# Kernel optimization log

Hardware: AMD Instinct MI355X
Metric: run time of the kernel (lower is better)

## Reference

```python
import math
import jax
import jax.numpy as jnp
from jax import lax

D_MODEL = 1024
BATCH = 8
SEQ = 2048
DEPTH = 4

GRID_W = 64
CTX_LEN = 256
N_MIXERS = 3
D_FF = 4 * D_MODEL
NORM_EPS = 1e-6
ROPE_BASE = 10000.0

A_HEADS = 8
A_DQK = D_MODEL // (2 * A_HEADS)
A_DV = D_MODEL // A_HEADS
A_CHUNK = 128
A_IN = 2 * A_HEADS * A_DQK + A_HEADS * A_DV + D_MODEL + 4 * A_HEADS

SWA_HEADS = 16
SWA_KV_HEADS = 4
SWA_DH = D_MODEL // SWA_HEADS
SWA_GROUP = SWA_HEADS // SWA_KV_HEADS
WINDOW = 128
SWA_BLOCK = WINDOW
SWA_IN = (SWA_HEADS + 2 * SWA_KV_HEADS) * SWA_DH

DIFF_HEADS = 8
DIFF_DH = D_MODEL // (2 * DIFF_HEADS)
DIFF_DV = 2 * DIFF_DH
DIFF_BLOCK = 128
DIFF_IN = 4 * DIFF_HEADS * DIFF_DH + DIFF_HEADS * DIFF_DV

N_MLSTM = (DEPTH + N_MIXERS - 1) // N_MIXERS
N_SWA = (DEPTH + N_MIXERS - 2) // N_MIXERS
N_DIFF = (DEPTH + N_MIXERS - 3) // N_MIXERS


F32 = jnp.float32


def _rms_norm(x, g):
    xf = x.astype(F32)
    y = xf * lax.rsqrt(jnp.mean(xf * xf, axis=-1, keepdims=True) + NORM_EPS)
    return (y * g.astype(F32)).astype(x.dtype)


def _modulate(x, shift, scale):
    return x * (1.0 + scale) + shift


def _sq_relu_mlp(u, w1, w2):
    return jnp.square(jax.nn.relu(u @ w1)) @ w2


def _axial_rope_tables(n_tok, head_dim):
    rows = n_tok // GRID_W
    row = jnp.repeat(jnp.arange(rows, dtype=jnp.int32), GRID_W).astype(F32)
    col = jnp.tile(jnp.arange(GRID_W, dtype=jnp.int32), rows).astype(F32)
    quarter = head_dim // 4
    inv = ROPE_BASE ** (-jnp.arange(quarter, dtype=F32) / quarter)
    ang = jnp.concatenate([row[:, None] * inv, col[:, None] * inv], axis=-1)
    return jnp.cos(ang), jnp.sin(ang)


def _apply_rope(x, cos, sin):
    half = x.shape[-1] // 2
    x1, x2 = x[..., :half], x[..., half:]
    cs = cos[:, None, :].astype(x.dtype)
    sn = sin[:, None, :].astype(x.dtype)
    return jnp.concatenate([x1 * cs - x2 * sn, x1 * sn + x2 * cs], axis=-1)


def _to_chunks(t):
    bsz, n, h = t.shape[:3]
    t = t.reshape((bsz, n // A_CHUNK, A_CHUNK, h) + t.shape[3:])
    return jnp.moveaxis(t, 3, 1)


def _from_chunks(t):
    t = jnp.moveaxis(t, 1, 3)
    return t.reshape((t.shape[0], t.shape[1] * t.shape[2]) + t.shape[3:])


def _mlstm_direction(q, k, v, log_i, log_f, state, need_out):
    k_c, v_c = _to_chunks(k), _to_chunks(v)
    li, lf = _to_chunks(log_i), _to_chunks(log_f)
    b = jnp.cumsum(lf, axis=-1)
    b_last = b[..., -1]
    a = b_last[..., None] - b + li
    g = jnp.max(a, axis=-1)
    w = jnp.exp(a - g[..., None])
    kv = jnp.einsum("bhcs,bhcsd,bhcse->bhcde", w, k_c, v_c)
    kn = jnp.einsum("bhcs,bhcsd->bhcd", w, k_c)

    def step(carry, xs):
        c_st, n_st, m_st = carry
        bl, gj, kvj, knj = xs
        m_new = jnp.maximum(bl + m_st, gj)
        decay = jnp.exp(bl + m_st - m_new)
        inject = jnp.exp(gj - m_new)
        c_new = decay[..., None, None] * c_st + inject[..., None, None] * kvj
        n_new = decay[..., None] * n_st + inject[..., None] * knj
        return (c_new, n_new, m_new), (c_st, n_st, m_st)

    xs = (jnp.moveaxis(b_last, 2, 0), jnp.moveaxis(g, 2, 0), jnp.moveaxis(kv, 2, 0), jnp.moveaxis(kn, 2, 0))
    final, starts = lax.scan(step, state, xs)
    if not need_out:
        return None, final
    c0 = jnp.moveaxis(starts[0], 0, 2)
    n0 = jnp.moveaxis(starts[1], 0, 2)
    m0 = jnp.moveaxis(starts[2], 0, 2)
    q_c = _to_chunks(q)
    L = q_c.shape[-2]
    d = b[..., :, None] - b[..., None, :] + li[..., None, :]
    d = jnp.where(jnp.tril(jnp.ones((L, L), dtype=bool)), d, -jnp.inf)
    inter = b + m0[..., None]
    m_t = jnp.maximum(jnp.max(d, axis=-1), inter)
    wq = jnp.exp(d - m_t[..., None]) * jnp.einsum("bhctd,bhcsd->bhcts", q_c, k_c)
    carry_w = jnp.exp(inter - m_t)
    num = jnp.einsum("bhcts,bhcse->bhcte", wq, v_c) + carry_w[..., None] * jnp.einsum("bhctd,bhcde->bhcte", q_c, c0)
    den = jnp.sum(wq, axis=-1) + carry_w * jnp.einsum("bhctd,bhcd->bhct", q_c, n0)
    h = num / jnp.maximum(jnp.abs(den), jnp.exp(-m_t))[..., None]
    return _from_chunks(h), final


def _mlstm_mixer(u_ctx, u_lat, w_in, gate_b, head_norm, w_out, need_ctx):
    qk = A_HEADS * A_DQK
    vd = A_HEADS * A_DV
    splits = [qk, 2 * qk, 2 * qk + vd, 2 * qk + vd + D_MODEL]

    def project(u):
        bsz, n = u.shape[:2]
        q, k, v, o, gates = jnp.split(u @ w_in, splits, axis=-1)
        q = q.astype(F32).reshape(bsz, n, A_HEADS, A_DQK)
        k = k.astype(F32).reshape(bsz, n, A_HEADS, A_DQK) * (A_DQK ** -0.5)
        v = v.astype(F32).reshape(bsz, n, A_HEADS, A_DV)
        gates = gates.astype(F32).reshape(bsz, n, 4, A_HEADS) + gate_b.astype(F32)
        fwd = (gates[:, :, 0], jax.nn.log_sigmoid(gates[:, :, 1]))
        bwd = (gates[:, :, 2], jax.nn.log_sigmoid(gates[:, :, 3]))
        return q, k, v, o, fwd, bwd

    def flip(t):
        return jnp.flip(t, axis=1)

    cq, ck, cv, co, cf, cb = project(u_ctx)
    lq, lk, lv, lo, lf, lb = project(u_lat)
    bsz = u_lat.shape[0]
    zero = (jnp.zeros((bsz, A_HEADS, A_DQK, A_DV), F32), jnp.zeros((bsz, A_HEADS, A_DQK), F32),
            jnp.zeros((bsz, A_HEADS), F32))
    hcf, st_f = _mlstm_direction(cq, ck, cv, cf[0], cf[1], zero, need_ctx)
    hcb, st_b = _mlstm_direction(flip(cq), flip(ck), flip(cv), flip(cb[0]), flip(cb[1]), zero, need_ctx)
    hlf, _ = _mlstm_direction(lq, lk, lv, lf[0], lf[1], st_f, True)
    hlb, _ = _mlstm_direction(flip(lq), flip(lk), flip(lv), flip(lb[0]), flip(lb[1]), st_b, True)

    def finish(hf, hb, o):
        hs = hf + flip(hb)
        hn = hs * lax.rsqrt(jnp.mean(hs * hs, axis=-1, keepdims=True) + NORM_EPS)
        hn = hn * head_norm.astype(F32).reshape(A_HEADS, A_DV)
        bsz_, n = hs.shape[:2]
        return (hn.reshape(bsz_, n, vd).astype(o.dtype) * jax.nn.sigmoid(o)) @ w_out

    y_lat = finish(hlf, hlb, lo)
    y_ctx = finish(hcf, hcb, co) if need_ctx else None
    return y_lat, y_ctx


def _swa_mixer(u_ctx, u_lat, w_in, sink, w_out, cos, sin, need_ctx):
    scale = SWA_DH ** -0.5
    sink_g = sink.astype(F32).reshape(SWA_KV_HEADS, SWA_GROUP)[:, :, None]

    def project(u):
        bsz, n = u.shape[:2]
        q, k, v = jnp.split(u @ w_in, [SWA_HEADS * SWA_DH, (SWA_HEADS + SWA_KV_HEADS) * SWA_DH], axis=-1)
        return (q.reshape(bsz, n, SWA_HEADS, SWA_DH), k.reshape(bsz, n, SWA_KV_HEADS, SWA_DH),
                v.reshape(bsz, n, SWA_KV_HEADS, SWA_DH))

    cq, ck, cv = project(u_ctx)
    lq, lk, lv = project(u_lat)
    lq = _apply_rope(lq, cos, sin)
    lk = _apply_rope(lk, cos, sin)
    bsz, n_tok = u_lat.shape[:2]
    nb = n_tok // SWA_BLOCK
    kp = jnp.pad(lk, ((0, 0), (SWA_BLOCK, SWA_BLOCK), (0, 0), (0, 0)))
    vp = jnp.pad(lv, ((0, 0), (SWA_BLOCK, SWA_BLOCK), (0, 0), (0, 0)))
    q_blocks = jnp.moveaxis(lq.reshape(bsz, nb, SWA_BLOCK, SWA_KV_HEADS, SWA_GROUP, SWA_DH), 1, 0)
    q_idx = jnp.arange(SWA_BLOCK)[:, None]
    k_idx = jnp.arange(3 * SWA_BLOCK)[None, :]
    rel = k_idx - SWA_BLOCK - q_idx

    def block(args):
        j, qb = args
        kb = lax.dynamic_slice_in_dim(kp, j * SWA_BLOCK, 3 * SWA_BLOCK, axis=1)
        vb = lax.dynamic_slice_in_dim(vp, j * SWA_BLOCK, 3 * SWA_BLOCK, axis=1)
        kpos = j * SWA_BLOCK - SWA_BLOCK + k_idx
        valid = (jnp.abs(rel) <= WINDOW) & (kpos >= 0) & (kpos < n_tok)
        s_lat = jnp.einsum("bqhgd,bkhd->bhgqk", qb, kb).astype(F32) * scale
        s_lat = jnp.where(valid, s_lat, -jnp.inf)
        s_ctx = jnp.einsum("bqhgd,bchd->bhgqc", qb, ck).astype(F32) * scale
        m = jnp.maximum(jnp.maximum(jnp.max(s_lat, -1), jnp.max(s_ctx, -1)), sink_g)
        p_lat = jnp.exp(s_lat - m[..., None])
        p_ctx = jnp.exp(s_ctx - m[..., None])
        den = jnp.sum(p_lat, -1) + jnp.sum(p_ctx, -1) + jnp.exp(sink_g - m)
        o = jnp.einsum("bhgqk,bkhd->bqhgd", p_lat, vb) + jnp.einsum("bhgqc,bchd->bqhgd", p_ctx, cv)
        return o / jnp.moveaxis(den, 3, 1)[..., None]

    o_lat = lax.map(block, (jnp.arange(nb), q_blocks))
    o_lat = jnp.moveaxis(o_lat, 0, 1).reshape(bsz, n_tok, SWA_HEADS * SWA_DH)
    y_lat = o_lat.astype(u_lat.dtype) @ w_out
    if not need_ctx:
        return y_lat, None
    n_ctx = u_ctx.shape[1]
    cqg = cq.reshape(bsz, n_ctx, SWA_KV_HEADS, SWA_GROUP, SWA_DH)
    s = jnp.einsum("bqhgd,bchd->bhgqc", cqg, ck).astype(F32) * scale
    m = jnp.maximum(jnp.max(s, -1), sink_g)
    p = jnp.exp(s - m[..., None])
    den = jnp.sum(p, -1) + jnp.exp(sink_g - m)
    o_ctx = jnp.einsum("bhgqc,bchd->bqhgd", p, cv) / jnp.moveaxis(den, 3, 1)[..., None]
    y_ctx = o_ctx.reshape(bsz, n_ctx, SWA_HEADS * SWA_DH).astype(u_ctx.dtype) @ w_out
    return y_lat, y_ctx


def _diff_mixer(u_ctx, u_lat, w_in, lam_q1, lam_k1, lam_q2, lam_k2, head_norm, w_out, cos, sin,
                layer_idx, need_ctx):
    scale = DIFF_DH ** -0.5
    lam_init = 0.8 - 0.6 * math.exp(-0.3 * layer_idx)
    lam = (jnp.exp(jnp.sum(lam_q1.astype(F32) * lam_k1.astype(F32)))
           - jnp.exp(jnp.sum(lam_q2.astype(F32) * lam_k2.astype(F32))) + lam_init)
    qk = 2 * DIFF_HEADS * DIFF_DH

    def project(u, rope):
        bsz, n = u.shape[:2]
        q, k, v = jnp.split(u @ w_in, [qk, 2 * qk], axis=-1)
        q = q.reshape(bsz, n, 2 * DIFF_HEADS, DIFF_DH)
        k = k.reshape(bsz, n, 2 * DIFF_HEADS, DIFF_DH)
        if rope:
            q = _apply_rope(q, cos, sin)
            k = _apply_rope(k, cos, sin)
        return (q.reshape(bsz, n, DIFF_HEADS, 2, DIFF_DH), k.reshape(bsz, n, DIFF_HEADS, 2, DIFF_DH),
                v.reshape(bsz, n, DIFF_HEADS, DIFF_DV))

    def finish(o, dtype):
        od = o[:, :, :, 0] - lam * o[:, :, :, 1]
# ... rest of the reference not shown
```

## Files before the change

kernel.hip:

```cpp
#include <hip/hip_runtime.h>
#include <hip/hip_cooperative_groups.h>
#include <cstdio>
#include <cstdint>
namespace cg = cooperative_groups;
namespace pg8 {
#define PG8_LAS __attribute__((address_space(3)))
typedef unsigned short bf16_t;
typedef short bf16x8 __attribute__((ext_vector_type(8)));
typedef float f32x4 __attribute__((ext_vector_type(4)));
typedef unsigned u32x4 __attribute__((ext_vector_type(4)));
constexpr int BM = 256, BK = 64, HALF = 128, HTB = HALF * BK * 2  , STAGE_BYTES = 8 * HTB, NXCD = 8, WGM = 8;

__host__ __device__ __forceinline__ int lds_byte(int r, int c) { const int st = (r >> 4) * 2 + (c >> 5), rr = r & 15, cc = c & 31, ob = rr * 64 + cc * 2; return st * 1024 + (ob ^ (((ob >> 9) & 1) << 5)); }
__host__ __device__ __forceinline__ void stage_rc(int b, int& R, int& C) { const int st = b / 1024, sb = b % 1024, swz = sb ^ (((sb >> 9) & 1) << 5); R = (st >> 1) * 16 + swz / 64; C = (st & 1) * 32 + (swz % 64) / 2; }
__host__ __device__ __forceinline__ int perm32(int rho) { const int n = rho >> 4, i = rho & 15; return 8 * (i >> 2) + 4 * n + (i & 3); }

struct Unit { int pm, pn, pk; };
struct Gemm { const bf16_t* A; const bf16_t* Bt; int M, N, K, ldk; };

struct StaticOrder {
    int nM, nN, nwg, G, c;
    __host__ __device__ void init(int M, int N, int G_, int c_) { nM = M / BM; nN = N / BM; nwg = nM * nN; G = G_; c = c_; }
    __host__ __device__ bool next(int i, Unit& u) const {
        const long L = (long)i * G + c; if (L >= nwg) return false;
// ... 164 lines not shown
DI float bflo(unsigned u) { return __uint_as_float(u << 16); }
DI float bfhi(unsigned u) { return __uint_as_float(u & 0xffff0000u); }
DI float bf1(unsigned short u) { return __uint_as_float(((unsigned)u) << 16); }
DI float wave_sum(float v) {
#pragma unroll
    for (int o = 1; o < 64; o <<= 1) v += __shfl_xor(v, o);
    return v;
}
DI int crow(int i, int h) { return (i & 3) + 8 * (i >> 2) + 4 * h; }
DI s16x4 vtr(const LAS char* p) { return __builtin_bit_cast(s16x4, __builtin_amdgcn_ds_read_tr16_b64_v4i16((LAS v4i16_t*)p)); }
DI bf16x8 cat8(s16x4 lo, s16x4 hi) { return __builtin_shufflevector(lo, hi, 0, 1, 2, 3, 4, 5, 6, 7); }
template <int S> DI bf16x8 packP(const f32x16& x) {
    u32x4 p; p.x = pk2(x[8 * S + 0], x[8 * S + 1]); p.y = pk2(x[8 * S + 2], x[8 * S + 3]); p.z = pk2(x[8 * S + 4], x[8 * S + 5]); p.w = pk2(x[8 * S + 6], x[8 * S + 7]);
    return __builtin_bit_cast(bf16x8, p);
}
#define LDS_WAIT() asm volatile("s_waitcnt lgkmcnt(0)" ::: "memory")

struct EpiQKV {
    static constexpr bool PERM = true, AFTER_DRAIN = false;
    bf16_t* O; int ldc; int rope_cols; const float* rope;
    DI void operator()(const f32x4 (&acc)[2][2][4][2], const pg8::Unit& u, int wr, int wc, int fr, int fq) const {
        const int row0 = u.pm * 256 + wr * 64 + fr, col0 = u.pn * 256 + wc * 32 + 8 * fq;
        const bool do_rope = (u.pn * 256 < rope_cols) && (u.pm < 64);
#pragma unroll
        for (int ai = 0; ai < 2; ++ai)
#pragma unroll
            for (int m = 0; m < 4; ++m) {
                const int row = row0 + ai * 128 + m * 16; bf16_t* rowp = O + (size_t)row * ldc + col0; const int t = row & 2047;
#pragma unroll
                for (int bj = 0; bj < 2; ++bj) {
// ... 25 lines not shown
            for (int m = 0; m < 4; ++m) {
                bf16_t* rowp = O + (size_t)(row0 + ai * 128 + m * 16) * ldc + col0;
#pragma unroll
                for (int bj = 0; bj < 2; ++bj) {
                    f32x4 v0 = acc[ai][bj][m][0], v1 = acc[ai][bj][m][1];
#pragma unroll
                    for (int e = 0; e < 4; ++e) { float a = fmaxf(v0[e], 0.f), b = fmaxf(v1[e], 0.f); v0[e] = a * a; v1[e] = b * b; }
                    u32x4 w; w.x = pk2(v0[0], v0[1]); w.y = pk2(v0[2], v0[3]); w.z = pk2(v1[0], v1[1]); w.w = pk2(v1[2], v1[3]);
                    *(u32x4*)(rowp + bj * 128) = w;
                }
            }
    }
};
struct EpiResid {
    static constexpr bool PERM = true, AFTER_DRAIN = false;
    float* hlat; float* hctx; const float* gate_base; float gscale;
    DI void operator()(const f32x4 (&acc)[2][2][4][2], const pg8::Unit& u, int wr, int wc, int fr, int fq) const {
        const int idx = u.pm < 64 ? (u.pm >> 3) : 8;
        float* hb = u.pm < 64 ? hlat + (size_t)u.pm * 256 * DM : hctx + (size_t)(u.pm - 64) * 256 * DM;
        const int col0 = u.pn * 256 + wc * 32 + 8 * fq;
        const float* gp = gate_base + idx * 6144 + col0;
        float* rowp0 = hb + (size_t)(wr * 64 + fr) * DM + col0;
#pragma unroll
        for (int bj = 0; bj < 2; ++bj)
#pragma unroll
            for (int n = 0; n < 2; ++n) {
                const f32x4 g = *(const f32x4*)(gp + bj * 128 + 4 * n) * gscale;
#pragma unroll
                for (int ai = 0; ai < 2; ++ai)
#pragma unroll
                    for (int m = 0; m < 4; ++m) {
                        float* p = rowp0 + (size_t)(ai * 128 + m * 16) * DM + bj * 128 + 4 * n;
                        f32x4 h0 = *(f32x4*)p; h0 = h0 + g * acc[ai][bj][m][n]; *(f32x4*)p = h0;
                    }
            }
    }
};

struct EpiPartial {
    static constexpr bool PERM = true, AFTER_DRAIN = false;
    float* part; int rows;
    DI void operator()(const f32x4 (&acc)[2][2][4][2], const pg8::Unit& u, int wr, int wc, int fr, int fq) const {
        float* base = part + ((size_t)u.pk * rows + u.pm * 256 + wr * 64 + fr) * DM + u.pn * 256 + wc * 32 + 8 * fq;
#pragma unroll
        for (int ai = 0; ai < 2; ++ai)
#pragma unroll
            for (int m = 0; m < 4; ++m)
#pragma unroll
                for (int bj = 0; bj < 2; ++bj) { float* p = base + (size_t)(ai * 128 + m * 16) * DM + bj * 128; *(f32x4*)p = acc[ai][bj][m][0]; *(f32x4*)(p + 4) = acc[ai][bj][m][1]; }
    }
};

DI void norm_row(float* hrow, const float* g, const float* shift, const float* scale, bf16_t* orow, int lane, const float* part, int nsplit, size_t pstride, const float* pgate) {
// ... 121 lines not shown
            c_lo = t0 == 0 ? 2 : (t0 == 64 ? 1 : 0); int c_hi = (2176 - t0) / 64; if (c_hi > 5) c_hi = 5; n_lat = c_hi - c_lo; }
        else { const int v = u - 1024; b = v >> 4; kvh = (v >> 2) & 3; qrow0 = MLAT + b * CTX + (v & 3) * 64; }
        const int n = n_lat + 4;
        const int qrow = qrow0 + 32 * th + r, hq = kvh * 4 + g;
        bf16x8 qf[4];
#pragma unroll
        for (int s = 0; s < 4; ++s) qf[s] = *(const bf16x8*)(QKV + (size_t)qrow * NIN_B + hq * 64 + 16 * s + 8 * h);
        float m = sink[hq] * 1.4426950408889634f, l = (h == 0) ? 1.f : 0.f;
        f32x16 O[2];
#pragma unroll
        for (int i = 0; i < 16; ++i) { O[0][i] = 0.f; O[1][i] = 0.f; }
        u32x4 kreg, vreg;
        { const int base = (0 < n_lat) ? b * SEQ + t0 - 128 + 64 * c_lo : MLAT + b * CTX;
          const bf16_t* gp = QKV + (size_t)(base + srow) * NIN_B + kvh * 64 + piece * 8; kreg = *(const u32x4*)(gp + 1024); vreg = *(const u32x4*)(gp + 1280); }
        for (int i = 0; i < n; ++i) {
            __syncthreads();
            *(LAS u32x4*)(Kimg + srow * 144 + piece * 16) = kreg; *(LAS u32x4*)(Vimg + srow * 192 + piece * 16) = vreg;
            __syncthreads();
            if (i + 1 < n) { const int ii = i + 1; const int base = (ii < n_lat) ? b * SEQ + t0 - 128 + 64 * (c_lo + ii) : MLAT + b * CTX + 64 * (ii - n_lat);
                const bf16_t* gp = QKV + (size_t)(base + srow) * NIN_B + kvh * 64 + piece * 8; kreg = *(const u32x4*)(gp + 1024); vreg = *(const u32x4*)(gp + 1280); }
            const bool masked = i < n_lat; const int kpos0 = t0 - 128 + 64 * (c_lo + i), qp = t0 + 32 * th + r;
            {
                f32x16 S0, S1;
#pragma unroll
                for (int e = 0; e < 16; ++e) { S0[e] = 0.f; S1[e] = 0.f; }
#pragma unroll
                for (int s = 0; s < 4; ++s) { const LAS char* kp = Kimg + r * 144 + (16 * s + 8 * h) * 2;
                    const bf16x8 kf0 = *(const LAS bf16x8*)kp, kf1 = *(const LAS bf16x8*)(kp + 32 * 144); S0 = MFMA32(kf0, qf[s], S0); S1 = MFMA32(kf1, qf[s], S1); }
                if (masked) {
#pragma unroll
                    for (int e = 0; e < 16; ++e) { const int d = kpos0 + crow(e, h) - qp; if (d > 128 || d < -128) S0[e] = -INFINITY; if (d + 32 > 128 || d + 32 < -128) S1[e] = -INFINITY; }
                }
                float tmax = fmaxf(S0[0], S1[0]);
// ... 41 lines not shown
    const int wofs = srow * 272 + piece * 16, wofsv = srow * 320 + piece * 16;
    const int nunits = 1024 + (need_ctx ? 128 : 0);
    const int vcu = (gridDim.x % 8 == 0) ? (blockIdx.x & 7) * (gridDim.x >> 3) + (blockIdx.x >> 3) : blockIdx.x;
    for (int u = vcu; u < nunits; u += gridDim.x) {
        int b, hh, qrow0, n_lat;
        if (u < 1024) { b = u >> 7; hh = (u >> 4) & 7; qrow0 = b * SEQ + (u & 15) * 128; n_lat = 32; }
        else { const int v = u - 1024; b = v >> 4; hh = (v >> 1) & 7; qrow0 = MLAT + b * CTX + (v & 1) * 128; n_lat = 0; }
        const int n = n_lat + 4;
        const int qrow = qrow0 + 32 * tb + r;
        const bf16_t* gbase = QKV + (size_t)srow * NIN_C + hh * 128 + piece * 8;
#define DF_ROWS(ii) ((ii) < n_lat ? b * SEQ + 64 * (ii) : MLAT + b * CTX + 64 * ((ii) - n_lat))
#define DF_LOADK(ii) do { const bf16_t* gp_ = gbase + (size_t)DF_ROWS(ii) * NIN_C; kreg[0] = *(const u32x4*)(gp_ + 1024); kreg[1] = *(const u32x4*)(gp_ + 1024 + 64); } while (0)
#define DF_LOADV(ii) do { const bf16_t* gp_ = gbase + (size_t)DF_ROWS(ii) * NIN_C; vreg[0] = *(const u32x4*)(gp_ + 2048); vreg[1] = *(const u32x4*)(gp_ + 2048 + 64); } while (0)
#define DF_WRITEK(buf) do { *(LAS u32x4*)(Kb + (buf) * IMG + wofs) = kreg[0]; *(LAS u32x4*)(Kb + (buf) * IMG + wofs + 128) = kreg[1]; } while (0)
#define DF_WRITEV(buf) do { *(LAS u32x4*)(Vb + (buf) * VIMG + wofsv) = vreg[0]; *(LAS u32x4*)(Vb + (buf) * VIMG + wofsv + 128) = vreg[1]; } while (0)
#define DF_QK(Sa, Sb, buf) do { _Pragma("unroll") for (int e = 0; e < 16; ++e) { Sa[e] = 0.f; Sb[e] = 0.f; } \
            _Pragma("unroll") for (int s = 0; s < 4; ++s) { const LAS char* kp = Kb + (buf) * IMG + r * 272 + mp * 128 + (16 * s + 8 * h) * 2; \
                const bf16x8 kf0 = *(const LAS bf16x8*)kp, kf1 = *(const LAS bf16x8*)(kp + 32 * 272); Sa = MFMA32(kf0, qf[s], Sa); Sb = MFMA32(kf1, qf[s], Sb); } } while (0)
        bf16x8 qf[4];
#pragma unroll
        for (int s = 0; s < 4; ++s) qf[s] = *(const bf16x8*)(QKV + (size_t)qrow * NIN_C + (hh * 2 + mp) * 64 + 16 * s + 8 * h);
        float m = -INFINITY, l = 0.f;
        f32x16 O[4];
#pragma unroll
        for (int bk = 0; bk < 4; ++bk)
#pragma unroll
            for (int i = 0; i < 16; ++i) O[bk][i] = 0.f;
        u32x4 kreg[2], vreg[2];
        f32x16 S0, S1, T0, T1;
        __syncthreads();
        DF_LOADK(0); DF_LOADV(0); DF_WRITEK(0); DF_WRITEV(0);
        DF_LOADK(1); DF_WRITEK(1);
        DF_LOADK(2); DF_LOADV(1);
        __syncthreads();
        DF_QK(S0, S1, 0);
        __syncthreads();
        if (w >= 4) __syncthreads();
        for (int i = 0; i < n; ++i) {
            const int cur = i & 1;
            if (i + 2 < n) DF_WRITEK(cur);
            if (i + 3 < n) DF_LOADK(i + 3);
            if (i + 1 < n) DF_QK(T0, T1, cur ^ 1);
            float tmax = fmaxf(S0[0], S1[0]);
#pragma unroll
            for (int e = 1; e < 16; ++e) tmax = fmaxf(tmax, fmaxf(S0[e], S1[e]));
            tmax = fmaxf(tmax, __shfl_xor(tmax, 32));
            if (__any(tmax > m + 8.f)) {
                const float mn = fmaxf(m, tmax), alpha = __builtin_amdgcn_exp2f(m - mn); m = mn; l *= alpha;
#pragma unroll
                for (int bk = 0; bk < 4; ++bk)
#pragma unroll
                    for (int e = 0; e < 16; ++e) O[bk][e] *= alpha;
            }
            float ls = 0.f;
#pragma unroll
            for (int e = 0; e < 16; ++e) { S0[e] = __builtin_amdgcn_exp2f(S0[e] - m); S1[e] = __builtin_amdgcn_exp2f(S1[e] - m); ls += S0[e] + S1[e]; }
            l += ls;
            const bf16x8 pa0 = packP<0>(S0), pa1 = packP<1>(S0), pb0 = packP<0>(S1), pb1 = packP<1>(S1);
            __syncthreads();
            if (i + 1 < n) DF_WRITEV(cur ^ 1);
            if (i + 2 < n) DF_LOADV(i + 2);
#pragma unroll
            for (int blk = 0; blk < 4; ++blk) {
                const LAS char* vp = Vb + cur * VIMG + (4 * h + q4) * 320 + 2 * (32 * blk + 16 * g1) + 8 * p4;
                const bf16x8 vf0 = cat8(vtr(vp), vtr(vp + 8 * 320)), vf1 = cat8(vtr(vp + 16 * 320), vtr(vp + 24 * 320));
                const bf16x8 vf2 = cat8(vtr(vp + 32 * 320), vtr(vp + 40 * 320)), vf3 = cat8(vtr(vp + 48 * 320), vtr(vp + 56 * 320));
                O[blk] = MFMA32(vf0, pa0, O[blk]); O[blk] = MFMA32(vf1, pa1, O[blk]); O[blk] = MFMA32(vf2, pb0, O[blk]); O[blk] = MFMA32(vf3, pb1, O[blk]);
            }
            S0 = T0; S1 = T1;
            __syncthreads();
        }
        if (w < 4) __syncthreads();
#undef DF_ROWS
#undef DF_LOADK
#undef DF_LOADV
#undef DF_WRITEK
#undef DF_WRITEV
#undef DF_QK
        const float inv = 1.f / (l + __shfl_xor(l, 32));
        if (mp == 1) {
#pragma unroll
            for (int blk = 0; blk < 4; ++blk)
#pragma unroll
                for (int e = 0; e < 16; ++e) X[(tb * 128 + 32 * blk + crow(e, h)) * 32 + r] = O[blk][e] * inv;
        }
        __syncthreads();
        if (mp == 0) {
// ... 83 lines not shown
                for (int k = 0; k < 2; ++k) { u32x4 o;
#pragma unroll
                    for (int e = 0; e < 4; ++e) o[e] = pk2(bflo(kreg[k][e]) * us, bfhi(kreg[k][e]) * us);
                    *(LAS u32x4*)(Kimg + srow * 144 + 64 * k + pc * 16) = o; }
                *(LAS u32x4*)(Vimg + srow * 192 + pc * 16) = vreg[0]; *(LAS u32x4*)(Vimg + srow * 192 + 64 + pc * 16) = vreg[1];
                if (st_wave) {
#pragma unroll
                    for (int ig = 0; ig < 4; ++ig) { u32x2 o; o.x = pk2(Cacc[4 * ig], Cacc[4 * ig + 1]); o.y = pk2(Cacc[4 * ig + 2], Cacc[4 * ig + 3]);
                        *(LAS u32x2*)(Cimg + (32 * db + r) * 192 + 2 * (32 * dvb + 8 * ig + 4 * h)) = o; }
                }
                if (tid < 64 && ci > 0) { float nn = dec_prev * n0[tid];
#pragma unroll
                    for (int p = 0; p < 8; ++p) nn += npart[p * 64 + tid];
                    n0[tid] = nn; }
            }
            __syncthreads();
            if (ci + 1 < 18) ML_LOAD(ci + 1);
            {
                const int t = 32 * tb + r;
                const float c_t = fmaxf(Mv[ci * 128 + t], m0), b_t = bv[ci * 128 + t], r_t = __expf(c127 - c_t);
                bf16x8 qf[4];
#pragma unroll
                for (int ks = 0; ks < 4; ++ks) qf[ks] = *(const LAS bf16x8*)(Qimg + t * 144 + (16 * ks + 8 * h) * 2);
                f32x16 acc;
#pragma unroll
                for (int e = 0; e < 16; ++e) acc[e] = 0.f;
                float dn = 0.f;
#pragma unroll
                for (int ks = 0; ks < 4; ++ks) {
                    const LAS char* cp = Cimg + (16 * ks + 8 * h + q4) * 192 + 2 * (32 * dvq + 16 * g1) + 8 * p4;
                    const bf16x8 cf = cat8(vtr(cp), vtr(cp + 4 * 192));
// ... 40 lines not shown
                for (int ks = 0; ks < 8; ++ks) {
                    const LAS char* vp = Vimg + (16 * ks + 8 * h + q4) * 192 + 2 * (32 * dvb + 16 * g1) + 8 * p4;
                    const bf16x8 vf = cat8(vtr(vp), vtr(vp + 4 * 192));
                    const LAS char* kp = Kimg + (16 * ks + 8 * h + q4) * 144 + 2 * (32 * db + 16 * g1) + 8 * p4;
                    const bf16x8 kf = cat8(vtr(kp), vtr(kp + 4 * 144));
                    Cacc = MFMA32(vf, kf, Cacc);
                }
            }
            {
                const int d = tid & 63; float np_ = 0.f;
#pragma unroll
                for (int s = 0; s < 16; ++s) np_ += bf1(*(const LAS unsigned short*)(Kimg + (16 * w + s) * 144 + 2 * d));
                npart[w * 64 + d] = np_;
            }
            dec_prev = dec; m0 = blast[ci] + c127;
            __syncthreads();
        }
#undef ML_LOAD
#undef ML_BASE
    }
    __syncthreads();
}

DI void mlstm_finish_row(const bf16_t* HF, const bf16_t* HB, const bf16_t* QKV, const float* hnorm, bf16_t* Obuf, int row, int lane) {
    const int c0 = 16 * lane;
    const u32x4 f0 = *(const u32x4*)(HF + (size_t)row * DM + c0), f1 = *(const u32x4*)(HF + (size_t)row * DM + c0 + 8);
    const u32x4 b0 = *(const u32x4*)(HB + (size_t)row * DM + c0), b1 = *(const u32x4*)(HB + (size_t)row * DM + c0 + 8);
    const u32x4 o0 = *(const u32x4*)(QKV + (size_t)row * NIN_A + 2048 + c0), o1 = *(const u32x4*)(QKV + (size_t)row * NIN_A + 2048 + c0 + 8);
    float hs[16], og[16];
#pragma unroll
    for (int k = 0; k < 4; ++k) { hs[2 * k] = bflo(f0[k]) + bflo(b0[k]); hs[2 * k + 1] = bfhi(f0[k]) + bfhi(b0[k]); hs[8 + 2 * k] = bflo(f1[k]) + bflo(b1[k]); hs[8 + 2 * k + 1] = bfhi(f1[k]) + bfhi(b1[k]);
// ... 3 lines not shown
    for (int k = 0; k < 16; ++k) ss += hs[k] * hs[k];
    ss += __shfl_xor(ss, 1); ss += __shfl_xor(ss, 2); ss += __shfl_xor(ss, 4);
    const float rstd = 1.f / sqrtf(ss * (1.f / 128.f) + EPS);
    float y[16];
#pragma unroll
    for (int k = 0; k < 16; ++k) y[k] = hs[k] * rstd * hnorm[c0 + k] * (1.f / (1.f + __expf(-og[k])));
    u32x4 w0, w1; w0.x = pk2(y[0], y[1]); w0.y = pk2(y[2], y[3]); w0.z = pk2(y[4], y[5]); w0.w = pk2(y[6], y[7]);
    w1.x = pk2(y[8], y[9]); w1.y = pk2(y[10], y[11]); w1.z = pk2(y[12], y[13]); w1.w = pk2(y[14], y[15]);
    *(u32x4*)(Obuf + (size_t)row * DM + c0) = w0; *(u32x4*)(Obuf + (size_t)row * DM + c0 + 8) = w1;
}
DI void p0_phase(const Params& P, LAS char* lds) {
    int tid_ = threadIdx.x; asm volatile("" : "+v"(tid_)); const int tid = tid_;
    float* mods = (float*)(P.ws + WS_MODS); float* rope = (float*)(P.ws + WS_ROPE); float* hc = (float*)(P.ws + WS_HC);
    const float* c = P.in[1]; const float* cctx = P.in[3]; const float* ada_w = P.in[4]; const float* ada_b = P.in[5];
    { const size_t gt = (size_t)blockIdx.x * NTHREADS + tid, gs = (size_t)gridDim.x * NTHREADS;
      const f32x4* xs = (const f32x4*)P.in[0]; f32x4* xd = (f32x4*)P.out;
      for (size_t i = gt; i < (size_t)MLAT * DM / 4; i += gs) xd[i] = xs[i];
      const f32x4* cs = (const f32x4*)P.in[2]; f32x4* cd = (f32x4*)hc;
      for (size_t i = gt; i < (size_t)MCTX * DM / 4; i += gs) cd[i] = cs[i];
      for (size_t i = gt; i < (size_t)SEQ * 32; i += gs) { const int t = (int)(i >> 5), j = (int)(i & 31);
          const float pos = (float)((j < 16) ? (t >> 6) : (t & 63)); const float inv = powf(10000.0f, -(float)(j & 15) / 16.0f); const float ang = pos * inv;
          rope[2 * i] = cosf(ang); rope[2 * i + 1] = sinf(ang); } }
    LAS float* sc = (LAS float*)lds;
    LAS float* part = sc + 9 * 1024;
    for (int i = tid; i < 9 * 1024; i += NTHREADS) { const int idx = i >> 10, k = i & 1023; const float v = idx < 8 ? c[idx * 1024 + k] : cctx[k]; sc[i] = v / (1.f + expf(-v)); }
    __syncthreads();
    for (int item = blockIdx.x; item < 4 * 48; item += gridDim.x) {
        const int l = item / 48, cb = item % 48, col = tid & 127, kq = tid >> 7;
        const float* W = ada_w + (size_t)l * 1024 * 6144 + cb * 128 + col;
        float acc[9];
#pragma unroll
        for (int i = 0; i < 9; ++i) acc[i] = 0.f;
// ... 7 lines not shown
        for (int o = tid; o < 9 * 128; o += NTHREADS) { const int i = o >> 7, cc = o & 127;
            const float s = (part[(0 * 9 + i) * 128 + cc] + part[(1 * 9 + i) * 128 + cc]) + (part[(2 * 9 + i) * 128 + cc] + part[(3 * 9 + i) * 128 + cc]) + ada_b[l * 6144 + cb * 128 + cc];
            mods[(size_t)(l * 9 + i) * 6144 + cb * 128 + cc] = s; }
        __syncthreads();
    }
}

__global__ void __launch_bounds__(NTHREADS, 2) mega(Params P) {
    extern __shared__ __attribute__((aligned(16))) unsigned char lds_raw[];
    LAS char* lds = (LAS char*)lds_raw;
    cg::grid_group grid = cg::this_grid();
#define THIN_IDS int tid_ = threadIdx.x; asm volatile("" : "+v"(tid_)); const int lane = tid_ & 63, wave = __builtin_amdgcn_readfirstlane(tid_ >> 6); const int gw = blockIdx.x * 8 + wave, NGW = gridDim.x * 8;
    const int lo = P.ph_lo, hi = P.ph_hi;
    int ph = 0;
#define RUN(k) ((k) >= lo && (k) < hi)
#define SEAM(k) do { if ((k) >= lo && (k) + 1 < hi) { if ((k) == 0) { grid.sync(); bar = xcd_barrier_post((unsigned*)(ws + WS_BARW), (volatile LAS unsigned*)(lds + LDS_BYTES - 64)); } else xcd_barrier(bar); } } while (0)
    unsigned char* ws = P.ws;
    float* mods = (float*)(ws + WS_MODS); const float* rope = (const float*)(ws + WS_ROPE); float* hc = (float*)(ws + WS_HC);
    bf16_t* Win = (bf16_t*)(ws + WS_WIN); bf16_t* Wout = (bf16_t*)(ws + WS_WOUT); bf16_t* W1 = (bf16_t*)(ws + WS_W1); bf16_t* W2 = (bf16_t*)(ws + WS_W2);
    bf16_t* Abuf = (bf16_t*)(ws + WS_ABUF); bf16_t* BIG = (bf16_t*)(ws + WS_BIG); bf16_t* HF = (bf16_t*)(ws + WS_HF); bf16_t* HB = (bf16_t*)(ws + WS_HB);
    float* hlat = P.out; float* PART = (float*)(ws + WS_HF);
    XcdBarrier bar; bar.bar = (unsigned*)(ws + WS_BARW); bar.x = 0; bar.st = (volatile LAS unsigned*)(lds + LDS_BYTES - 64);
    if (threadIdx.x < 16) ((volatile LAS unsigned*)(lds + LDS_BYTES - 64))[threadIdx.x] = 0u;
    if (blockIdx.x == 0 && lo == 0) for (int i = threadIdx.x; i < XCD_BAR_WORDS; i += NTHREADS) ((unsigned*)(ws + WS_BARW))[i] = 0u;
    __syncthreads();

    #ifndef REP_P0
#define REP_P0 1
#endif
#ifndef REP_G24
#define REP_G24 1
#endif
#ifndef REP_N1
#define REP_N1 1
#endif
#ifndef REP_N2
#define REP_N2 1
#endif
#ifndef REP_G1
#define REP_G1 1
// ... 24 lines not shown
            const float* wo = kind == 0 ? P.in[13] + (size_t)slot * 1024 * 1024 : (kind == 1 ? P.in[16] : P.in[23]);
            cout = ConvDesc{wo, Wout, 1024, 1024, 1024, 0, 0, 0, 1.f};
            c1 = ConvDesc{P.in[8] + (size_t)l * 1024 * 4096, W1, 1024, 4096, 4096, 0, 0, 0, 1.f};
            c2 = ConvDesc{P.in[9] + (size_t)l * 4096 * 1024, W2, 4096, 1024, 1024, 0, 0, 0, 1.f};
            const int n_in = 16 * (Nin / 32), n_out = 16 * 32, n_1 = 16 * 128, n_2 = 64 * 32;
            for (int it = gw; it < n_in + n_out + n_1 + n_2; it += NGW) {
                int rr = it;
                if (rr < n_in) { conv_item(cin, scr, rr, lane); continue; } rr -= n_in;
                if (rr < n_out) { conv_item(cout, scr, rr, lane); continue; } rr -= n_out;
                if (rr < n_1) { conv_item(c1, scr, rr, lane); continue; } rr -= n_1;
                conv_item(c2, scr, rr, lane);
            }
            const float* gn = P.in[6] + l * DM;
            for (int row = gw; row < MTOT; row += NGW) {
                const int idx = row < MLAT ? (row >> 11) : 8;
                float* hrow = row < MLAT ? hlat + (size_t)row * DM : hc + (size_t)(row - MLAT) * DM;
                const bool fold = (row >= MLAT) && (l > 0);
                norm_row(hrow, gn, modl + idx * 6144 + 0 * 1024, modl + idx * 6144 + 1 * 1024, Abuf + (size_t)row * DM, lane,
                         fold ? PART + (size_t)(row - MLAT) * DM : nullptr, 8, (size_t)MCTX * DM, modl - 9 * 6144 + 8 * 6144 + 5 * 1024);
            }
        }
        SEAM(ph); ++ph;
        if (RUN(ph)) for (int rep = 0; rep < REP_G1; ++rep) {
            pg8::Gemm g{Abuf, Win, MTOT, Nin, DM, DM}; pg8::StaticOrder S; S.init(MTOT, Nin, gridDim.x, blockIdx.x);
            EpiQKV E{BIG, Nin, kind == 0 ? 0 : (kind == 1 ? 1280 : 2048), rope};
#ifndef DIS_G1
            pg8::gemm_phase<EpiQKV, pg8::StaticOrder, true, true>((LAS unsigned char*)lds, g, S, E);
#endif
        }
        SEAM(ph); ++ph;
        if (RUN(ph)) {
// ... 23 lines not shown
                diff_phase(lds, BIG, Abuf, P.in[22], lam, 1.f - lam_init, need_ctx);
#endif
#endif
            }
        }
        SEAM(ph); ++ph;
        if (kind == 0) {
            if (RUN(ph)) {
                THIN_IDS
                const float* hn = P.in[12] + slot * 1024;
                for (int row = gw; row < Mrows; row += NGW) mlstm_finish_row(HF, HB, BIG, hn, Abuf, row, lane);
            }
            SEAM(ph);
        }
        ++ph;
        if (RUN(ph)) for (int rep = 0; rep < REP_G24; ++rep) {
            pg8::Gemm g{Abuf, Wout, MLAT, DM, DM, DM}; pg8::StaticOrder S; S.init(MLAT, DM, gridDim.x, blockIdx.x);
            EpiResid E{hlat, hc, modl + 2 * 1024, 1.f / REP_G24};
#ifndef DIS_G2
            pg8::gemm_phase<EpiResid, pg8::StaticOrder, true, true>((LAS unsigned char*)lds, g, S, E);
            if (need_ctx) {
                pg8::Gemm g2{Abuf + (size_t)MLAT * DM, Wout, MCTX, DM, DM / 4, DM}; pg8::SplitOrder S2; S2.init(MCTX, DM, 4, gridDim.x, blockIdx.x);
                EpiPartial E2{PART, MCTX};
                pg8::gemm_phase<EpiPartial, pg8::SplitOrder, true, true>((LAS unsigned char*)lds, g2, S2, E2);
            }
#endif
        }
        SEAM(ph); ++ph;
        if (RUN(ph)) for (int rep = 0; rep < REP_N2; ++rep) {
            THIN_IDS
            const float* gn = P.in[7] + l * DM;
            for (int row = gw; row < Mrows; row += NGW) {
                const int idx = row < MLAT ? (row >> 11) : 8;
                float* hrow = row < MLAT ? hlat + (size_t)row * DM : hc + (size_t)(row - MLAT) * DM;
                const bool fold = (row >= MLAT);
                norm_row(hrow, gn, modl + idx * 6144 + 3 * 1024, modl + idx * 6144 + 4 * 1024, Abuf + (size_t)row * DM, lane,
                         fold ? PART + (size_t)(row - MLAT) * DM : nullptr, 4, (size_t)MCTX * DM, modl + 8 * 6144 + 2 * 1024);
            }
        }
        SEAM(ph); ++ph;
        if (RUN(ph)) for (int rep = 0; rep < REP_G3; ++rep) {
            pg8::Gemm g{Abuf, W1, Mrows, DFF, DM, DM}; pg8::StaticOrder S; S.init(Mrows, DFF, gridDim.x, blockIdx.x);
            EpiSqRelu E{BIG, DFF};
#ifndef DIS_G3
            pg8::gemm_phase<EpiSqRelu, pg8::StaticOrder, true, true>((LAS unsigned char*)lds, g, S, E);
#endif
        }
        SEAM(ph); ++ph;
        if (RUN(ph)) for (int rep = 0; rep < REP_G24; ++rep) {
            pg8::Gemm g{BIG, W2, MLAT, DM, DFF, DFF}; pg8::StaticOrder S; S.init(MLAT, DM, gridDim.x, blockIdx.x);
            EpiResid E{hlat, hc, modl + 5 * 1024, 1.f / REP_G24};
#ifndef DIS_G4
            pg8::gemm_phase<EpiResid, pg8::StaticOrder, true, true>((LAS unsigned char*)lds, g, S, E);
            if (need_ctx) {
                pg8::Gemm g2{BIG + (size_t)MLAT * DFF, W2, MCTX, DM, DFF / 8, DFF}; pg8::SplitOrder S2; S2.init(MCTX, DM, 8, gridDim.x, blockIdx.x);
                EpiPartial E2{PART, MCTX};
                pg8::gemm_phase<EpiPartial, pg8::SplitOrder, true, true>((LAS unsigned char*)lds, g2, S2, E2);
            }
#endif
        }
        SEAM(ph); ++ph;
    }
    if (RUN(ph)) {
        THIN_IDS
        for (int row = gw; row < MLAT; row += NGW) {
            float* hrow = hlat + (size_t)row * DM;
            const f32x4* xr = (const f32x4*)hrow + lane;
            f32x4 v[4]; float s = 0.f;
// ... 19 lines not shown
        int dev = 0, cus = 0, per_cu = 0;
        hipGetDevice(&dev); hipDeviceGetAttribute(&cus, hipDeviceAttributeMultiprocessorCount, dev);
        if (hipFuncSetAttribute((const void*)mega, hipFuncAttributeMaxDynamicSharedMemorySize, LDS_BYTES) != hipSuccess) { fprintf(stderr, "hipFuncSetAttribute failed\n"); grid = -1; return; }
        if (hipOccupancyMaxActiveBlocksPerMultiprocessor(&per_cu, (const void*)mega, NTHREADS, LDS_BYTES) != hipSuccess || per_cu < 1) { fprintf(stderr, "occupancy query: %d\n", per_cu); per_cu = 1; }
        (void)hipGetLastError();
        grid = cus * (per_cu > 1 ? 1 : per_cu);
    }
    if (grid < 0) return;
    Params p{};
    for (int i = 0; i < 25; ++i) p.in[i] = (const float*)d_in[i];
    p.out = (float*)d_out; p.ws = (unsigned char*)d_ws;
#if MK_MULTI
    for (int k = 0; k < N_PHASES; ++k) { p.ph_lo = k; p.ph_hi = k + 1; hipLaunchKernelGGL(mega, dim3(grid), dim3(NTHREADS), LDS_BYTES, stream, p); }
#else
    p.ph_lo = 0; p.ph_hi = N_PHASES;
    void* args[] = {&p};
    hipError_t e = hipLaunchCooperativeKernel((const void*)mega, dim3(grid), dim3(NTHREADS), args, LDS_BYTES, stream);
    if (e != hipSuccess) fprintf(stderr, "cooperative launch failed: %s (grid %d)\n", hipGetErrorString(e), grid);
#endif
}
```

Before: 3.107 ms.

## Trim barriers, skip input copy, and rework diff-attention softmax loop

```diff
diff --git a/kernel.hip b/kernel.hip
--- a/kernel.hip
+++ b/kernel.hip
@@ -202,6 +202,8 @@
     u32x4 p; p.x = pk2(x[8 * S + 0], x[8 * S + 1]); p.y = pk2(x[8 * S + 2], x[8 * S + 3]); p.z = pk2(x[8 * S + 4], x[8 * S + 5]); p.w = pk2(x[8 * S + 6], x[8 * S + 7]);
     return __builtin_bit_cast(bf16x8, p);
 }
+DI float max3f(float a, float b, float c) { float r; asm("v_max3_f32 %0, %1, %2, %3" : "=v"(r) : "v"(a), "v"(b), "v"(c)); return r; }
+#define WG_BAR() do { asm volatile("s_waitcnt lgkmcnt(0)" ::: "memory"); __builtin_amdgcn_s_barrier(); asm volatile("" ::: "memory"); } while (0)
 #define LDS_WAIT() asm volatile("s_waitcnt lgkmcnt(0)" ::: "memory")
 
 struct EpiQKV {
@@ -257,29 +259,27 @@
 };
 struct EpiResid {
     static constexpr bool PERM = true, AFTER_DRAIN = false;
-    float* hlat; float* hctx; const float* gate_base; float gscale;
+    const float* hin; float* hout; const float* gate_base;
     DI void operator()(const f32x4 (&acc)[2][2][4][2], const pg8::Unit& u, int wr, int wc, int fr, int fq) const {
-        const int idx = u.pm < 64 ? (u.pm >> 3) : 8;
-        float* hb = u.pm < 64 ? hlat + (size_t)u.pm * 256 * DM : hctx + (size_t)(u.pm - 64) * 256 * DM;
+        const int idx = u.pm >> 3;
         const int col0 = u.pn * 256 + wc * 32 + 8 * fq;
         const float* gp = gate_base + idx * 6144 + col0;
-        float* rowp0 = hb + (size_t)(wr * 64 + fr) * DM + col0;
+        const size_t off0 = ((size_t)u.pm * 256 + wr * 64 + fr) * DM + col0;
 #pragma unroll
         for (int bj = 0; bj < 2; ++bj)
 #pragma unroll
             for (int n = 0; n < 2; ++n) {
-                const f32x4 g = *(const f32x4*)(gp + bj * 128 + 4 * n) * gscale;
+                const f32x4 g = *(const f32x4*)(gp + bj * 128 + 4 * n);
 #pragma unroll
                 for (int ai = 0; ai < 2; ++ai)
 #pragma unroll
                     for (int m = 0; m < 4; ++m) {
-                        float* p = rowp0 + (size_t)(ai * 128 + m * 16) * DM + bj * 128 + 4 * n;
-                        f32x4 h0 = *(f32x4*)p; h0 = h0 + g * acc[ai][bj][m][n]; *(f32x4*)p = h0;
+                        const size_t off = off0 + (size_t)(ai * 128 + m * 16) * DM + bj * 128 + 4 * n;
+                        f32x4 h0 = *(const f32x4*)(hin + off); h0 = h0 + g * acc[ai][bj][m][n]; *(f32x4*)(hout + off) = h0;
                     }
             }
     }
 };
-
 struct EpiPartial {
     static constexpr bool PERM = true, AFTER_DRAIN = false;
     float* part; int rows;
@@ -431,9 +431,9 @@
         { const int base = (0 < n_lat) ? b * SEQ + t0 - 128 + 64 * c_lo : MLAT + b * CTX;
           const bf16_t* gp = QKV + (size_t)(base + srow) * NIN_B + kvh * 64 + piece * 8; kreg = *(const u32x4*)(gp + 1024); vreg = *(const u32x4*)(gp + 1280); }
         for (int i = 0; i < n; ++i) {
-            __syncthreads();
+            WG_BAR();
             *(LAS u32x4*)(Kimg + srow * 144 + piece * 16) = kreg; *(LAS u32x4*)(Vimg + srow * 192 + piece * 16) = vreg;
-            __syncthreads();
+            WG_BAR();
             if (i + 1 < n) { const int ii = i + 1; const int base = (ii < n_lat) ? b * SEQ + t0 - 128 + 64 * (c_lo + ii) : MLAT + b * CTX + 64 * (ii - n_lat);
                 const bf16_t* gp = QKV + (size_t)(base + srow) * NIN_B + kvh * 64 + piece * 8; kreg = *(const u32x4*)(gp + 1024); vreg = *(const u32x4*)(gp + 1280); }
             const bool masked = i < n_lat; const int kpos0 = t0 - 128 + 64 * (c_lo + i), qp = t0 + 32 * th + r;
@@ -505,18 +505,47 @@
 #define DF_LOADV(ii) do { const bf16_t* gp_ = gbase + (size_t)DF_ROWS(ii) * NIN_C; vreg[0] = *(const u32x4*)(gp_ + 2048); vreg[1] = *(const u32x4*)(gp_ + 2048 + 64); } while (0)
 #define DF_WRITEK(buf) do { *(LAS u32x4*)(Kb + (buf) * IMG + wofs) = kreg[0]; *(LAS u32x4*)(Kb + (buf) * IMG + wofs + 128) = kreg[1]; } while (0)
 #define DF_WRITEV(buf) do { *(LAS u32x4*)(Vb + (buf) * VIMG + wofsv) = vreg[0]; *(LAS u32x4*)(Vb + (buf) * VIMG + wofsv + 128) = vreg[1]; } while (0)
-#define DF_QK(Sa, Sb, buf) do { _Pragma("unroll") for (int e = 0; e < 16; ++e) { Sa[e] = 0.f; Sb[e] = 0.f; } \
-            _Pragma("unroll") for (int s = 0; s < 4; ++s) { const LAS char* kp = Kb + (buf) * IMG + r * 272 + mp * 128 + (16 * s + 8 * h) * 2; \
-                const bf16x8 kf0 = *(const LAS bf16x8*)kp, kf1 = *(const LAS bf16x8*)(kp + 32 * 272); Sa = MFMA32(kf0, qf[s], Sa); Sb = MFMA32(kf1, qf[s], Sb); } } while (0)
+#define DF_QK(Sa, Sb, buf) do { _Pragma("unroll") for (int s = 0; s < 4; ++s) { const LAS char* kp = Kb + (buf) * IMG + r * 272 + mp * 128 + (16 * s + 8 * h) * 2; \
+                const bf16x8 kf0 = *(const LAS bf16x8*)kp, kf1 = *(const LAS bf16x8*)(kp + 32 * 272); \
+                if (s == 0) { Sa = MFMA32(kf0, qf[0], negm); Sb = MFMA32(kf1, qf[0], negm); } else { Sa = MFMA32(kf0, qf[s], Sa); Sb = MFMA32(kf1, qf[s], Sb); } } } while (0)
+#define DF_ITER(Sa, Sb, Ta, Tb, i) do { const int cur = (i) & 1; \
+            if ((i) + 2 < n) DF_WRITEK(cur); \
+            if ((i) + 3 < n) DF_LOADK((i) + 3); \
+            if ((i) + 1 < n) DF_QK(Ta, Tb, cur ^ 1); \
+            float tmax = max3f(Sa[0], Sa[1], Sa[2]); \
+            _Pragma("unroll") for (int e = 3; e < 15; e += 2) tmax = max3f(tmax, Sa[e], Sa[e + 1]); \
+            tmax = max3f(tmax, Sa[15], Sb[0]); \
+            _Pragma("unroll") for (int e = 1; e < 15; e += 2) tmax = max3f(tmax, Sb[e], Sb[e + 1]); \
+            tmax = fmaxf(tmax, Sb[15]); tmax = fmaxf(tmax, __shfl_xor(tmax, 32)); \
+            if ((i) == 0 || __any(tmax > 8.f)) {     \
+                const float d = ((i) == 0) ? tmax : fmaxf(tmax, 0.f), alpha = __builtin_amdgcn_exp2f(-d); l *= alpha; \
+                _Pragma("unroll") for (int bk = 0; bk < 4; ++bk) _Pragma("unroll") for (int e = 0; e < 16; ++e) O[bk][e] *= alpha; \
+                _Pragma("unroll") for (int e = 0; e < 16; ++e) { Sa[e] -= d; Sb[e] -= d; Ta[e] -= d; Tb[e] -= d; negm[e] -= d; } \
+            } \
+            float ls = 0.f; \
+            _Pragma("unroll") for (int e = 0; e < 16; ++e) { Sa[e] = __builtin_amdgcn_exp2f(Sa[e]); Sb[e] = __builtin_amdgcn_exp2f(Sb[e]); ls += Sa[e] + Sb[e]; } \
+            l += ls; \
+            const bf16x8 pa0 = packP<0>(Sa), pa1 = packP<1>(Sa), pb0 = packP<0>(Sb), pb1 = packP<1>(Sb); \
+            WG_BAR(); \
+            if ((i) + 1 < n) DF_WRITEV(cur ^ 1); \
+            if ((i) + 2 < n) DF_LOADV((i) + 2); \
+            _Pragma("unroll") for (int blk = 0; blk < 4; ++blk) { \
+                const LAS char* vp = Vb + cur * VIMG + (4 * h + q4) * 320 + 2 * (32 * blk + 16 * g1) + 8 * p4; \
+                const bf16x8 vf0 = cat8(vtr(vp), vtr(vp + 8 * 320)), vf1 = cat8(vtr(vp + 16 * 320), vtr(vp + 24 * 320)); \
+                const bf16x8 vf2 = cat8(vtr(vp + 32 * 320), vtr(vp + 40 * 320)), vf3 = cat8(vtr(vp + 48 * 320), vtr(vp + 56 * 320)); \
+                O[blk] = MFMA32(vf0, pa0, O[blk]); O[blk] = MFMA32(vf1, pa1, O[blk]); O[blk] = MFMA32(vf2, pb0, O[blk]); O[blk] = MFMA32(vf3, pb1, O[blk]); } \
+            WG_BAR(); } while (0)
         bf16x8 qf[4];
 #pragma unroll
         for (int s = 0; s < 4; ++s) qf[s] = *(const bf16x8*)(QKV + (size_t)qrow * NIN_C + (hh * 2 + mp) * 64 + 16 * s + 8 * h);
-        float m = -INFINITY, l = 0.f;
-        f32x16 O[4];
+        float l = 0.f;
+        f32x16 O[4], negm;
 #pragma unroll
         for (int bk = 0; bk < 4; ++bk)
 #pragma unroll
             for (int i = 0; i < 16; ++i) O[bk][i] = 0.f;
+#pragma unroll
+        for (int i = 0; i < 16; ++i) negm[i] = 0.f;
         u32x4 kreg[2], vreg[2];
         f32x16 S0, S1, T0, T1;
         __syncthreads();
@@ -527,41 +556,9 @@
         DF_QK(S0, S1, 0);
         __syncthreads();
         if (w >= 4) __syncthreads();
-        for (int i = 0; i < n; ++i) {
-            const int cur = i & 1;
-            if (i + 2 < n) DF_WRITEK(cur);
-            if (i + 3 < n) DF_LOADK(i + 3);
-            if (i + 1 < n) DF_QK(T0, T1, cur ^ 1);
-            float tmax = fmaxf(S0[0], S1[0]);
-#pragma unroll
-            for (int e = 1; e < 16; ++e) tmax = fmaxf(tmax, fmaxf(S0[e], S1[e]));
-            tmax = fmaxf(tmax, __shfl_xor(tmax, 32));
-            if (__any(tmax > m + 8.f)) {
-                const float mn = fmaxf(m, tmax), alpha = __builtin_amdgcn_exp2f(m - mn); m = mn; l *= alpha;
-#pragma unroll
-                for (int bk = 0; bk < 4; ++bk)
-#pragma unroll
-                    for (int e = 0; e < 16; ++e) O[bk][e] *= alpha;
-            }
-            float ls = 0.f;
-#pragma unroll
-            for (int e = 0; e < 16; ++e) { S0[e] = __builtin_amdgcn_exp2f(S0[e] - m); S1[e] = __builtin_amdgcn_exp2f(S1[e] - m); ls += S0[e] + S1[e]; }
-            l += ls;
-            const bf16x8 pa0 = packP<0>(S0), pa1 = packP<1>(S0), pb0 = packP<0>(S1), pb1 = packP<1>(S1);
-            __syncthreads();
-            if (i + 1 < n) DF_WRITEV(cur ^ 1);
-            if (i + 2 < n) DF_LOADV(i + 2);
-#pragma unroll
-            for (int blk = 0; blk < 4; ++blk) {
-                const LAS char* vp = Vb + cur * VIMG + (4 * h + q4) * 320 + 2 * (32 * blk + 16 * g1) + 8 * p4;
-                const bf16x8 vf0 = cat8(vtr(vp), vtr(vp + 8 * 320)), vf1 = cat8(vtr(vp + 16 * 320), vtr(vp + 24 * 320));
-                const bf16x8 vf2 = cat8(vtr(vp + 32 * 320), vtr(vp + 40 * 320)), vf3 = cat8(vtr(vp + 48 * 320), vtr(vp + 56 * 320));
-                O[blk] = MFMA32(vf0, pa0, O[blk]); O[blk] = MFMA32(vf1, pa1, O[blk]); O[blk] = MFMA32(vf2, pb0, O[blk]); O[blk] = MFMA32(vf3, pb1, O[blk]);
-            }
-            S0 = T0; S1 = T1;
-            __syncthreads();
-        }
+        for (int i = 0; i < n; i += 2) { DF_ITER(S0, S1, T0, T1, i); DF_ITER(T0, T1, S0, S1, i + 1); }
         if (w < 4) __syncthreads();
+#undef DF_ITER
 #undef DF_ROWS
 #undef DF_LOADK
 #undef DF_LOADV
@@ -675,7 +672,7 @@
                     for (int p = 0; p < 8; ++p) nn += npart[p * 64 + tid];
                     n0[tid] = nn; }
             }
-            __syncthreads();
+            WG_BAR();
             if (ci + 1 < 18) ML_LOAD(ci + 1);
             {
                 const int t = 32 * tb + r;
@@ -746,7 +743,7 @@
                 npart[w * 64 + d] = np_;
             }
             dec_prev = dec; m0 = blast[ci] + c127;
-            __syncthreads();
+            WG_BAR();
         }
 #undef ML_LOAD
 #undef ML_BASE
@@ -780,8 +777,6 @@
     float* mods = (float*)(P.ws + WS_MODS); float* rope = (float*)(P.ws + WS_ROPE); float* hc = (float*)(P.ws + WS_HC);
     const float* c = P.in[1]; const float* cctx = P.in[3]; const float* ada_w = P.in[4]; const float* ada_b = P.in[5];
     { const size_t gt = (size_t)blockIdx.x * NTHREADS + tid, gs = (size_t)gridDim.x * NTHREADS;
-      const f32x4* xs = (const f32x4*)P.in[0]; f32x4* xd = (f32x4*)P.out;
-      for (size_t i = gt; i < (size_t)MLAT * DM / 4; i += gs) xd[i] = xs[i];
       const f32x4* cs = (const f32x4*)P.in[2]; f32x4* cd = (f32x4*)hc;
       for (size_t i = gt; i < (size_t)MCTX * DM / 4; i += gs) cd[i] = cs[i];
       for (size_t i = gt; i < (size_t)SEQ * 32; i += gs) { const int t = (int)(i >> 5), j = (int)(i & 31);
@@ -819,7 +814,7 @@
     const int lo = P.ph_lo, hi = P.ph_hi;
     int ph = 0;
 #define RUN(k) ((k) >= lo && (k) < hi)
-#define SEAM(k) do { if ((k) >= lo && (k) + 1 < hi) { if ((k) == 0) { grid.sync(); bar = xcd_barrier_post((unsigned*)(ws + WS_BARW), (volatile LAS unsigned*)(lds + LDS_BYTES - 64)); } else xcd_barrier(bar); } } while (0)
+#define SEAM(k) do { if ((k) >= lo && (k) + 1 < hi) xcd_barrier(bar); } while (0)
     unsigned char* ws = P.ws;
     float* mods = (float*)(ws + WS_MODS); const float* rope = (const float*)(ws + WS_ROPE); float* hc = (float*)(ws + WS_HC);
     bf16_t* Win = (bf16_t*)(ws + WS_WIN); bf16_t* Wout = (bf16_t*)(ws + WS_WOUT); bf16_t* W1 = (bf16_t*)(ws + WS_W1); bf16_t* W2 = (bf16_t*)(ws + WS_W2);
@@ -827,8 +822,9 @@
     float* hlat = P.out; float* PART = (float*)(ws + WS_HF);
     XcdBarrier bar; bar.bar = (unsigned*)(ws + WS_BARW); bar.x = 0; bar.st = (volatile LAS unsigned*)(lds + LDS_BYTES - 64);
     if (threadIdx.x < 16) ((volatile LAS unsigned*)(lds + LDS_BYTES - 64))[threadIdx.x] = 0u;
-    if (blockIdx.x == 0 && lo == 0) for (int i = threadIdx.x; i < XCD_BAR_WORDS; i += NTHREADS) ((unsigned*)(ws + WS_BARW))[i] = 0u;
     __syncthreads();
+    if (lo < 0) grid.sync();
+    if (hi - lo > 1) bar = xcd_barrier_post((unsigned*)(ws + WS_BARW), (volatile LAS unsigned*)(lds + LDS_BYTES - 64));
 
     #ifndef REP_P0
 #define REP_P0 1
@@ -883,7 +879,7 @@
             const float* gn = P.in[6] + l * DM;
             for (int row = gw; row < MTOT; row += NGW) {
                 const int idx = row < MLAT ? (row >> 11) : 8;
-                float* hrow = row < MLAT ? hlat + (size_t)row * DM : hc + (size_t)(row - MLAT) * DM;
+                float* hrow = row < MLAT ? (l == 0 ? const_cast<float*>(P.in[0]) : hlat) + (size_t)row * DM : hc + (size_t)(row - MLAT) * DM;
                 const bool fold = (row >= MLAT) && (l > 0);
                 norm_row(hrow, gn, modl + idx * 6144 + 0 * 1024, modl + idx * 6144 + 1 * 1024, Abuf + (size_t)row * DM, lane,
                          fold ? PART + (size_t)(row - MLAT) * DM : nullptr, 8, (size_t)MCTX * DM, modl - 9 * 6144 + 8 * 6144 + 5 * 1024);
@@ -937,11 +933,11 @@
             SEAM(ph);
         }
         ++ph;
-        if (RUN(ph)) for (int rep = 0; rep < REP_G24; ++rep) {
+        if (RUN(ph)) {
             pg8::Gemm g{Abuf, Wout, MLAT, DM, DM, DM}; pg8::StaticOrder S; S.init(MLAT, DM, gridDim.x, blockIdx.x);
-            EpiResid E{hlat, hc, modl + 2 * 1024, 1.f / REP_G24};
+            EpiResid E{l == 0 ? P.in[0] : hlat, hlat, modl + 2 * 1024};
 #ifndef DIS_G2
-            pg8::gemm_phase<EpiResid, pg8::StaticOrder, true, true>((LAS unsigned char*)lds, g, S, E);
+            pg8::gemm_phase<EpiResid, pg8::StaticOrder, false, true>((LAS unsigned char*)lds, g, S, E);
             if (need_ctx) {
                 pg8::Gemm g2{Abuf + (size_t)MLAT * DM, Wout, MCTX, DM, DM / 4, DM}; pg8::SplitOrder S2; S2.init(MCTX, DM, 4, gridDim.x, blockIdx.x);
                 EpiPartial E2{PART, MCTX};
@@ -970,11 +966,11 @@
 #endif
         }
         SEAM(ph); ++ph;
-        if (RUN(ph)) for (int rep = 0; rep < REP_G24; ++rep) {
+        if (RUN(ph)) {
             pg8::Gemm g{BIG, W2, MLAT, DM, DFF, DFF}; pg8::StaticOrder S; S.init(MLAT, DM, gridDim.x, blockIdx.x);
-            EpiResid E{hlat, hc, modl + 5 * 1024, 1.f / REP_G24};
+            EpiResid E{hlat, hlat, modl + 5 * 1024};
 #ifndef DIS_G4
-            pg8::gemm_phase<EpiResid, pg8::StaticOrder, true, true>((LAS unsigned char*)lds, g, S, E);
+            pg8::gemm_phase<EpiResid, pg8::StaticOrder, false, true>((LAS unsigned char*)lds, g, S, E);
             if (need_ctx) {
                 pg8::Gemm g2{BIG + (size_t)MLAT * DFF, W2, MCTX, DM, DFF / 8, DFF}; pg8::SplitOrder S2; S2.init(MCTX, DM, 8, gridDim.x, blockIdx.x);
                 EpiPartial E2{PART, MCTX};
@@ -1024,6 +1020,7 @@
     for (int k = 0; k < N_PHASES; ++k) { p.ph_lo = k; p.ph_hi = k + 1; hipLaunchKernelGGL(mega, dim3(grid), dim3(NTHREADS), LDS_BYTES, stream, p); }
 #else
     p.ph_lo = 0; p.ph_hi = N_PHASES;
+    if (hipMemsetAsync((unsigned char*)d_ws + WS_BARW, 0, XCD_BAR_WORDS * 4, stream) != hipSuccess) { fprintf(stderr, "memset failed\n"); return; }
     void* args[] = {&p};
     hipError_t e = hipLaunchCooperativeKernel((const void*)mega, dim3(grid), dim3(NTHREADS), args, LDS_BYTES, stream);
     if (e != hipSuccess) fprintf(stderr, "cooperative launch failed: %s (grid %d)\n", hipGetErrorString(e), grid);
```

Result: faster. 2.998 ms (-3.5%).
